# Kernel optimization log

Hardware: AMD Instinct MI355X
Metric: run time of the kernel (lower is better)

The kernel has to match this reference:

```python
"""Two layers of a hybrid diffusion / flow-matching backbone over latent tokens with an un-noised context prefix.

Each layer: adaLN-modulated RMSNorm -> one combined input projection whose columns are split between two
parallel head groups (bidirectional RG-LRU recurrence | gated short convolution over the latent grid) ->
per-group RMSNorm, concatenation, one output projection -> gated residual; then adaLN-modulated RMSNorm ->
squared-ReLU MLP -> gated residual. Context tokens share all layer weights, are modulated by c_ctx, and only
read context; each latent scan starts from the final context state of its direction.

Inputs : x (BATCH, SEQ, D_MODEL), c (BATCH, D_MODEL), ctx (BATCH, CTX_LEN, D_MODEL), c_ctx (D_MODEL,),
         per-layer parameters stacked on a leading DEPTH axis.
Output : latent stream (BATCH, SEQ, D_MODEL) after the final RMSNorm.
"""
import jax, jax.numpy as jnp
from jax import lax

D_MODEL = 1024
BATCH = 8
SEQ = 2048
DEPTH = 2

GRID_W = 64
CTX_LEN = 256
D_LRU = D_MODEL // 2
D_CONV = D_MODEL - D_LRU
LRU_HEADS = 8
LRU_HEAD_DIM = D_LRU // LRU_HEADS
D_IN = 2 * D_LRU + 3 * D_CONV
D_FF = 4 * D_MODEL
LRU_CONV_W = 4
SHORT_CONV_W = 3
RG_C = 8.0
N_MOD = 6
EPS = 1e-6


def _rmsnorm(x, g):
    xf = x.astype(jnp.float32)
    y = xf * lax.rsqrt(jnp.mean(xf * xf, axis=-1, keepdims=True) + EPS)
    return (y * g.astype(jnp.float32)).astype(x.dtype)


def _modulate(h, shift, scale):
    return h * (1 + scale) + shift


def _dwconv1d(v, w, pad_lo, pad_hi):
    return lax.conv_general_dilated(v, w[:, None, :].astype(v.dtype), window_strides=(1,),
                                    padding=[(pad_lo, pad_hi)],
                                    dimension_numbers=('NWC', 'WIO', 'NWC'),
                                    feature_group_count=v.shape[-1])


def _dwconv2d(v, w):
    kh, kw, ch = w.shape
    return lax.conv_general_dilated(v, w[:, :, None, :].astype(v.dtype), window_strides=(1, 1),
                                    padding=[((kh - 1) // 2, kh // 2), ((kw - 1) // 2, kw // 2)],
                                    dimension_numbers=('NHWC', 'HWIO', 'NHWC'),
                                    feature_group_count=ch)


def _combine(e1, e2):
    a1, b1 = e1
    a2, b2 = e2
    return a1 * a2, a2 * b1 + b2


def _linear_scan(a, b, h0, reverse):
    if h0 is not None:
        edge = -1 if reverse else 0
        b = b.at[:, edge].add(a[:, edge] * h0)
    _, h = lax.associative_scan(_combine, (a, b), reverse=reverse, axis=1)
    return h


def _rglru_coeffs(v, w_a, b_a, w_x, b_x, lam):
    vf = v.astype(jnp.float32)
    vh = vf.reshape(vf.shape[:-1] + (LRU_HEADS, LRU_HEAD_DIM))
    r = jax.nn.sigmoid(jnp.einsum('bshd,hde->bshe', vh, w_a.astype(jnp.float32)).reshape(vf.shape)
                       + b_a.astype(jnp.float32))
    i = jax.nn.sigmoid(jnp.einsum('bshd,hde->bshe', vh, w_x.astype(jnp.float32)).reshape(vf.shape)
                       + b_x.astype(jnp.float32))
    log_a = -RG_C * r * jax.nn.softplus(-lam.astype(jnp.float32))
    a = jnp.exp(log_a)
    b = jnp.sqrt(-jnp.expm1(2.0 * log_a)) * (i * vf)
    return a, b


def _token_mixers(h_lat, h_ctx, w_in, conv4_w, conv4_b, gate_a_w, gate_a_b, gate_x_w, gate_x_b,
                  rg_lambda, conv3_w, g_out_lru, g_out_conv, w_out, ctx_out):
    bsz, seq, _ = h_lat.shape
    rows = seq // GRID_W
    dt = h_lat.dtype
    u_lat = h_lat @ w_in
    u_ctx = h_ctx @ (w_in if ctx_out else w_in[:, :D_LRU])

    v_lat = _dwconv1d(u_lat[..., :D_LRU], conv4_w, 1, 2) + conv4_b
    v_ctx = _dwconv1d(u_ctx[..., :D_LRU], conv4_w, 1, 2) + conv4_b
    hs_lat, hs_ctx = [], []
    for d, rev in enumerate((False, True)):
        a_c, b_c = _rglru_coeffs(v_ctx, gate_a_w[d], gate_a_b[d], gate_x_w[d], gate_x_b[d], rg_lambda[d])
        hc = _linear_scan(a_c, b_c, None, rev)
        h0 = hc[:, 0] if rev else hc[:, -1]
        a_l, b_l = _rglru_coeffs(v_lat, gate_a_w[d], gate_a_b[d], gate_x_w[d], gate_x_b[d], rg_lambda[d])
        hs_lat.append(_linear_scan(a_l, b_l, h0, rev))
        if ctx_out:
            hs_ctx.append(hc)
    y_lru_lat = jax.nn.gelu(u_lat[..., D_LRU:2 * D_LRU]) * (hs_lat[0] + hs_lat[1]).astype(dt)

    o = 2 * D_LRU
    xc, bg, cg = u_lat[..., o:o + D_CONV], u_lat[..., o + D_CONV:o + 2 * D_CONV], u_lat[..., o + 2 * D_CONV:]
    half = D_CONV // 2
    v = (cg * xc).reshape(bsz, rows, GRID_W, D_CONV)
    conv_row = _dwconv2d(v[..., :half], conv3_w[None, :, :half])
    conv_col = _dwconv2d(v[..., half:], conv3_w[:, None, half:])
    y_conv_lat = bg * jnp.concatenate([conv_row, conv_col], axis=-1).reshape(bsz, seq, D_CONV)

    out_lat = jnp.concatenate([_rmsnorm(y_lru_lat, g_out_lru), _rmsnorm(y_conv_lat, g_out_conv)], axis=-1) @ w_out
    if not ctx_out:
        return out_lat, None

    y_lru_ctx = jax.nn.gelu(u_ctx[..., D_LRU:2 * D_LRU]) * (hs_ctx[0] + hs_ctx[1]).astype(dt)
    xc_c, bg_c, cg_c = u_ctx[..., o:o + D_CONV], u_ctx[..., o + D_CONV:o + 2 * D_CONV], u_ctx[..., o + 2 * D_CONV:]
    y_conv_ctx = bg_c * _dwconv1d(cg_c * xc_c, conv3_w, 1, 1)
    out_ctx = jnp.concatenate([_rmsnorm(y_lru_ctx, g_out_lru), _rmsnorm(y_conv_ctx, g_out_conv)], axis=-1) @ w_out
    return out_lat, out_ctx


def _sq_relu_mlp(h, w1, w2):
    return jnp.square(jax.nn.relu(h @ w1)) @ w2


def setup_inputs(seed: int = 0) -> dict:
    key = jax.random.key(seed)
    ks = jax.random.split(key, 24)
    f32 = jnp.float32

    def nrm(k, shape, scale):
        return jax.random.normal(k, shape, f32) * scale

    u = jax.random.uniform(ks[13], (DEPTH, 2, D_LRU), f32, 0.9, 0.999)
    a_base = u ** (1.0 / RG_C)
    return {
        'x': nrm(ks[0], (BATCH, SEQ, D_MODEL), 1.0),
        'c': nrm(ks[1], (BATCH, D_MODEL), 1.0),
        'ctx': nrm(ks[2], (BATCH, CTX_LEN, D_MODEL), 1.0),
        'c_ctx': nrm(ks[3], (D_MODEL,), 1.0),
        'ada_w': nrm(ks[4], (DEPTH, D_MODEL, N_MOD * D_MODEL), 0.5 * D_MODEL ** -0.5),
        'ada_b': nrm(ks[5], (DEPTH, N_MOD * D_MODEL), 0.02),
        'norm1_g': 1.0 + nrm(ks[6], (DEPTH, D_MODEL), 0.02),
        'norm2_g': 1.0 + nrm(ks[7], (DEPTH, D_MODEL), 0.02),
        'w_in': nrm(ks[8], (DEPTH, D_MODEL, D_IN), D_MODEL ** -0.5),
        'conv4_w': nrm(ks[9], (DEPTH, LRU_CONV_W, D_LRU), LRU_CONV_W ** -0.5),
        'conv4_b': nrm(ks[10], (DEPTH, D_LRU), 0.02),
        'gate_a_w': nrm(ks[11], (DEPTH, 2, LRU_HEADS, LRU_HEAD_DIM, LRU_HEAD_DIM), LRU_HEAD_DIM ** -0.5),
        'gate_a_b': nrm(ks[12], (DEPTH, 2, D_LRU), 0.02),
        'gate_x_w': nrm(ks[14], (DEPTH, 2, LRU_HEADS, LRU_HEAD_DIM, LRU_HEAD_DIM), LRU_HEAD_DIM ** -0.5),
        'gate_x_b': nrm(ks[15], (DEPTH, 2, D_LRU), 0.02),
        'rg_lambda': jnp.log(a_base) - jnp.log1p(-a_base),
        'conv3_w': nrm(ks[16], (DEPTH, SHORT_CONV_W, D_CONV), SHORT_CONV_W ** -0.5),
        'g_out_lru': 1.0 + nrm(ks[17], (DEPTH, D_LRU), 0.02),
        'g_out_conv': 1.0 + nrm(ks[18], (DEPTH, D_CONV), 0.02),
        'w_out': nrm(ks[19], (DEPTH, D_MODEL, D_MODEL), D_MODEL ** -0.5),
        'w_mlp1': nrm(ks[20], (DEPTH, D_MODEL, D_FF), D_MODEL ** -0.5),
        'w_mlp2': nrm(ks[21], (DEPTH, D_FF, D_MODEL), D_FF ** -0.5),
        'final_g': 1.0 + nrm(ks[22], (D_MODEL,), 0.02),
    }


def reference(x, c, ctx, c_ctx, ada_w, ada_b, norm1_g, norm2_g, w_in, conv4_w, conv4_b, gate_a_w, gate_a_b,
              gate_x_w, gate_x_b, rg_lambda, conv3_w, g_out_lru, g_out_conv, w_out, w_mlp1, w_mlp2, final_g):
    silu_c = jax.nn.silu(c)
    silu_cc = jax.nn.silu(c_ctx)
    for l in range(DEPTH):
        last = l == DEPTH - 1
        mod_lat = (silu_c @ ada_w[l] + ada_b[l])[:, None, :]
        mod_ctx = silu_cc @ ada_w[l] + ada_b[l]
        sh1, sc1, g1, sh2, sc2, g2 = jnp.split(mod_lat, N_MOD, axis=-1)
        sh1c, sc1c, g1c, sh2c, sc2c, g2c = jnp.split(mod_ctx, N_MOD, axis=-1)

        h_lat = _modulate(_rmsnorm(x, norm1_g[l]), sh1, sc1)
        h_ctx = _modulate(_rmsnorm(ctx, norm1_g[l]), sh1c, sc1c)
        mix_lat, mix_ctx = _token_mixers(h_lat, h_ctx, w_in[l], conv4_w[l], conv4_b[l], gate_a_w[l], gate_a_b[l],
                                         gate_x_w[l], gate_x_b[l], rg_lambda[l], conv3_w[l], g_out_lru[l],
                                         g_out_conv[l], w_out[l], not last)
        x = x + g1 * mix_lat
        x = x + g2 * _sq_relu_mlp(_modulate(_rmsnorm(x, norm2_g[l]), sh2, sc2), w_mlp1[l], w_mlp2[l])
        if not last:
            ctx = ctx + g1c * mix_ctx
            ctx = ctx + g2c * _sq_relu_mlp(_modulate(_rmsnorm(ctx, norm2_g[l]), sh2c, sc2c), w_mlp1[l], w_mlp2[l])
    return _rmsnorm(x, final_g)
```

## Files before the change

### kernel.hip

```cpp
#include <hip/hip_runtime.h>
#include <hip/hip_cooperative_groups.h>
#include <cstdio>
#include <cstdint>
namespace cg = cooperative_groups;
namespace pg8 {
#define PG8_LAS __attribute__((address_space(3)))
typedef unsigned short bf16_t;
typedef short bf16x8 __attribute__((ext_vector_type(8)));
typedef float f32x4 __attribute__((ext_vector_type(4)));
typedef unsigned u32x4 __attribute__((ext_vector_type(4)));
constexpr int BM = 256, BK = 64, HALF = 128, HTB = HALF * BK * 2  , STAGE_BYTES = 8 * HTB, NXCD = 8, WGM = 8;

__host__ __device__ __forceinline__ int lds_byte(int r, int c) { const int st = (r >> 4) * 2 + (c >> 5), rr = r & 15, cc = c & 31, ob = rr * 64 + cc * 2; return st * 1024 + (ob ^ (((ob >> 9) & 1) << 5)); }
__host__ __device__ __forceinline__ void stage_rc(int b, int& R, int& C) { const int st = b / 1024, sb = b % 1024, swz = sb ^ (((sb >> 9) & 1) << 5); R = (st >> 1) * 16 + swz / 64; C = (st & 1) * 32 + (swz % 64) / 2; }
__host__ __device__ __forceinline__ int perm32(int rho) { const int n = rho >> 4, i = rho & 15; return 8 * (i >> 2) + 4 * n + (i & 3); }

struct Unit { int pm, pn; };
struct Gemm { const bf16_t* A; const bf16_t* Bt; int M, N, K; };

struct StaticOrder {
    int nM, nN, nwg, G, c;
    __host__ __device__ void init(int M, int N, int G_, int c_) { nM = M / BM; nN = N / BM; nwg = nM * nN; G = G_; c = c_; }
    __host__ __device__ bool next(int i, Unit& u) const {
        const long L = (long)i * G + c; if (L >= nwg) return false;
// ... 331 lines not shown
constexpr int DIN = 2560, DFF = 4096, DL = 512, NMOD = 6144;
constexpr int NCHUNK = MT / 64;
constexpr int NTHREADS = 512;
constexpr int LDS_BYTES = 147456;

constexpr size_t MiB = 1u << 20;
constexpr size_t WS_MOD = 0;
constexpr size_t WS_BIN = WS_MOD + 2 * 9 * 6144 * 4;
constexpr size_t WS_B1  = WS_BIN + 2 * 9 * 2560 * 4;
constexpr size_t WS_LC  = WS_B1 + 2 * 9 * 4096 * 4;
constexpr size_t WS_WG  = WS_LC + 2 * 512 * 8 * 4;
constexpr size_t WS_CS  = WS_WG + 2 * 8 * 4 * 64 * 64 * 2;
constexpr size_t WS_SSQ = WS_CS + (size_t)NCHUNK * 2 * 2 * 512 * 4;
constexpr size_t WS_YSL = WS_SSQ + (size_t)MT * 16 * 4;
constexpr size_t WS_YSC = WS_YSL + (size_t)MT * 8 * 4;
constexpr size_t WS_SMALL_END = WS_YSC + (size_t)MT * 4;
static_assert(WS_SMALL_END <= 8 * MiB, "small tables");
constexpr size_t WS_BAR = 6 * MiB, BAR_ZERO_BYTES = 16384;
constexpr size_t WS_W = 8 * MiB;
constexpr size_t W_LAYER = 23 * MiB, W_IN = 0, W_OUT = 5 * MiB, W_1 = 7 * MiB, W_2 = 15 * MiB;
constexpr size_t WS_XC = 54 * MiB;
constexpr size_t WS_XS = 62 * MiB;
constexpr size_t WS_H = 98 * MiB;
constexpr size_t WS_U = 98 * MiB;
constexpr size_t WS_Y = 188 * MiB;
constexpr size_t WS_END = 242 * MiB;

struct Args { const float* in[23]; float* out; unsigned char* ws; };
enum { I_X = 0, I_C, I_CTX, I_CCTX, I_ADAW, I_ADAB, I_N1G, I_N2G, I_WIN, I_C4W, I_C4B, I_GAW, I_GAB, I_GXW, I_GXB, I_LAM, I_C3W, I_GOL, I_GOC, I_WOUT, I_W1, I_W2, I_FING };

__device__ __forceinline__ float wave_sum(float v) {
#pragma unroll
    for (int o = 1; o < 64; o <<= 1) v += __shfl_xor(v, o);
    return v;
}
__device__ __forceinline__ float sigmoid_f(float x) { return __builtin_amdgcn_rcpf(1.0f + __builtin_amdgcn_exp2f(-1.44269504089f * x)); }
__device__ __forceinline__ float gelu_tanh(float x) { const float z = 0.7978845608f * (x + 0.044715f * x * x * x); return x * sigmoid_f(2.0f * z); }
__device__ __forceinline__ void unpack8(const u32x4 w, float (&f)[8]) {
    f[0] = __uint_as_float(w.x << 16); f[1] = __uint_as_float(w.x & 0xffff0000u); f[2] = __uint_as_float(w.y << 16); f[3] = __uint_as_float(w.y & 0xffff0000u);
    f[4] = __uint_as_float(w.z << 16); f[5] = __uint_as_float(w.z & 0xffff0000u); f[6] = __uint_as_float(w.w << 16); f[7] = __uint_as_float(w.w & 0xffff0000u);
}
__device__ __forceinline__ u32x4 pack8(const float (&f)[8]) { u32x4 w; w.x = cvt_pk_bf16(f[0], f[1]); w.y = cvt_pk_bf16(f[2], f[3]); w.z = cvt_pk_bf16(f[4], f[5]); w.w = cvt_pk_bf16(f[6], f[7]); return w; }

__device__ __forceinline__ void transpose_item(const float* W, int K, int N, bf16_t* WT, const float* ks, LAS float* scr, int item, int lane) {
    const int nblk = N / 32, kb = item / nblk, nb = item % nblk, k0 = 64 * kb, n0 = 32 * nb;
#pragma unroll 8
    for (int i = 0; i < 32; ++i) { const int kk = 2 * i + (lane >> 5); float v = W[(size_t)(k0 + kk) * N + n0 + (lane & 31)]; if (ks) v *= ks[k0 + kk]; scr[kk * 33 + (lane & 31)] = v; }
    asm volatile("s_waitcnt lgkmcnt(0)" ::: "memory");
    const int c = lane & 7;
#pragma unroll
    for (int j = 0; j < 4; ++j) { const int n = (lane >> 3) + 8 * j; const LAS float* s = scr + (8 * c) * 33 + n;
        u32x4 o; o.x = cvt_pk_bf16(s[0 * 33], s[1 * 33]); o.y = cvt_pk_bf16(s[2 * 33], s[3 * 33]); o.z = cvt_pk_bf16(s[4 * 33], s[5 * 33]); o.w = cvt_pk_bf16(s[6 * 33], s[7 * 33]);
        *(u32x4*)(WT + (size_t)(n0 + n) * K + k0 + 8 * c) = o; }
    asm volatile("s_waitcnt lgkmcnt(0)" ::: "memory");
}

__device__ __forceinline__ void gemv9_item(LAS float* Sx, LAS float* red, const float* W, int N, int n0, float* out, const float* addb, int tid) {
    const int lane = tid & 63, wid = tid >> 6;
    float acc[9];
#pragma unroll
    for (int b = 0; b < 9; ++b) acc[b] = 0.f;
    const float* wp = W + (size_t)(wid * 128) * N + n0 + lane;
#pragma unroll 8
    for (int k = 0; k < 128; ++k) {
        const float wv = wp[(size_t)k * N];
        const LAS float* s = Sx + (wid * 128 + k) * 12;
        const f32x4 s0 = *(const LAS f32x4*)s, s1 = *(const LAS f32x4*)(s + 4); const float s8 = s[8];
        acc[0] += s0[0] * wv; acc[1] += s0[1] * wv; acc[2] += s0[2] * wv; acc[3] += s0[3] * wv;
        acc[4] += s1[0] * wv; acc[5] += s1[1] * wv; acc[6] += s1[2] * wv; acc[7] += s1[3] * wv; acc[8] += s8 * wv;
    }
#pragma unroll
    for (int b = 0; b < 9; ++b) red[(wid * 9 + b) * 64 + lane] = acc[b];
    __syncthreads();
    for (int idx = tid; idx < 576; idx += NTHREADS) {
        const int b = idx >> 6, ln = idx & 63; float s = 0.f;
#pragma unroll
        for (int w = 0; w < 8; ++w) s += red[(w * 9 + b) * 64 + ln];
        out[(size_t)b * N + n0 + ln] = s + (addb ? addb[n0 + ln] : 0.f);
    }
    __syncthreads();
}

struct MixP { const bf16_t* U; bf16_t* Y; float* CS; float* YSL; float* YSC; const bf16_t* WG; const float* LC; const float* c4w; const float* c4b; const float* c3w; };

template <bool APPLY>
__device__ __forceinline__ void lru_unit(LAS unsigned char* lds, const MixP& P, int cgi, int h, int tid) {
    const int lane = tid & 63, wid = tid >> 6;
    LAS bf16_t* Vb = (LAS bf16_t*)lds;
    LAS float* Vf = (LAS float*)(lds + 9216);
    LAS float* AF = Vf + 64 * 68; LAS float* BF = AF + 64 * 68; LAS float* AR = BF + 64 * 68; LAS float* BR = AR + 64 * 68;
    const bool is_ctx = cgi >= 256;
    const int row0 = cgi * 64;
    const int bidx = is_ctx ? ((cgi - 256) >> 2) : (cgi >> 5);
    const int j = is_ctx ? ((cgi - 256) & 3) : (cgi & 31);
    const int tseq0 = j * 64, slen = is_ctx ? CTXL : SEQ;
    {
        const int t = tid >> 3, c8 = (tid & 7) * 8, ch = h * 64 + c8;
        float v[8];
        { const f32x4 b0 = *(const f32x4*)(P.c4b + ch), b1 = *(const f32x4*)(P.c4b + ch + 4); v[0] = b0[0]; v[1] = b0[1]; v[2] = b0[2]; v[3] = b0[3]; v[4] = b1[0]; v[5] = b1[1]; v[6] = b1[2]; v[7] = b1[3]; }
#pragma unroll
        for (int k = 0; k < 4; ++k) {
            const int ts = tseq0 + t + k - 1;
            if (ts >= 0 && ts < slen) {
                const u32x4 w = *(const u32x4*)(P.U + (size_t)(row0 + t + k - 1) * DIN + ch);
                float uf[8]; unpack8(w, uf);
                const f32x4 w0 = *(const f32x4*)(P.c4w + k * DL + ch), w1 = *(const f32x4*)(P.c4w + k * DL + ch + 4);
                v[0] += w0[0] * uf[0]; v[1] += w0[1] * uf[1]; v[2] += w0[2] * uf[2]; v[3] += w0[3] * uf[3];
                v[4] += w1[0] * uf[4]; v[5] += w1[1] * uf[5]; v[6] += w1[2] * uf[6]; v[7] += w1[3] * uf[7];
            }
        }
        *(LAS u32x4*)(Vb + t * 72 + c8) = pack8(v);
        *(LAS f32x4*)(Vf + t * 68 + c8) = (f32x4){v[0], v[1], v[2], v[3]};
        *(LAS f32x4*)(Vf + t * 68 + c8 + 4) = (f32x4){v[4], v[5], v[6], v[7]};
    }
    float carry = 0.f;
    if (APPLY && wid < 2) {
        const int dir = wid;
        const float* cs = P.CS + (size_t)dir * 1024 + h * 64 + lane;
        const int cbase = 256 + 4 * bidx, sbase = is_ctx ? cbase : 32 * bidx, sn = is_ctx ? 4 : 32;
        if (dir == 0) {
            if (!is_ctx) for (int c = 0; c < 4; ++c) { const float* p = cs + (size_t)(cbase + c) * 2048; carry = p[0] * carry + p[512]; }
            for (int c = 0; c < j; ++c) { const float* p = cs + (size_t)(sbase + c) * 2048; carry = p[0] * carry + p[512]; }
        } else {
            if (!is_ctx) for (int c = 3; c >= 0; --c) { const float* p = cs + (size_t)(cbase + c) * 2048; carry = p[0] * carry + p[512]; }
            for (int c = sn - 1; c > j; --c) { const float* p = cs + (size_t)(sbase + c) * 2048; carry = p[0] * carry + p[512]; }
        }
    }
    __syncthreads();
    {
        const int fr = lane & 15, fq = lane >> 4, mt = wid >> 1;
        bf16x8 vfrag[2];
#pragma unroll
        for (int ks = 0; ks < 2; ++ks) vfrag[ks] = *(const LAS bf16x8*)(Vb + (16 * mt + fr) * 72 + ks * 32 + fq * 8);
        const bf16_t* wg = P.WG + (size_t)h * 4 * 4096;
        const int t = 16 * mt + fr;
#pragma unroll
        for (int cqi = 0; cqi < 2; ++cqi) {
            const int cq = 2 * (wid & 1) + cqi;
            f32x4 acc[4];
#pragma unroll
            for (int g = 0; g < 4; ++g) {
                acc[g] = (f32x4){0.f, 0.f, 0.f, 0.f};
#pragma unroll
                for (int ks = 0; ks < 2; ++ks) {
                    const bf16x8 wf = *(const bf16x8*)(wg + g * 4096 + (16 * cq + fr) * 64 + ks * 32 + fq * 8);
                    acc[g] = __builtin_amdgcn_mfma_f32_16x16x32_bf16(wf, vfrag[ks], acc[g], 0, 0, 0);
                }
            }
            const int c0 = 16 * cq + 4 * fq;
            const f32x4 vv = *(const LAS f32x4*)(Vf + t * 68 + c0);
            f32x4 af, bf, ar, br;
#pragma unroll
            for (int r = 0; r < 4; ++r) {
                const float* lc = P.LC + (size_t)(h * 64 + c0 + r) * 8;
                const f32x4 l0 = *(const f32x4*)lc, l1 = *(const f32x4*)(lc + 4);
                { const float rr = sigmoid_f(acc[0][r] + l0[0]), ii = sigmoid_f(acc[1][r] + l0[1]); const float a = __builtin_amdgcn_exp2f(-l0[2] * rr);
                  af[r] = a; bf[r] = __builtin_amdgcn_sqrtf(fmaxf(1.0f - a * a, 0.f)) * (ii * vv[r]); }
                { const float rr = sigmoid_f(acc[2][r] + l0[3]), ii = sigmoid_f(acc[3][r] + l1[0]); const float a = __builtin_amdgcn_exp2f(-l1[1] * rr);
                  ar[r] = a; br[r] = __builtin_amdgcn_sqrtf(fmaxf(1.0f - a * a, 0.f)) * (ii * vv[r]); }
            }
            *(LAS f32x4*)(AF + t * 68 + c0) = af; *(LAS f32x4*)(BF + t * 68 + c0) = bf; *(LAS f32x4*)(AR + t * 68 + c0) = ar; *(LAS f32x4*)(BR + t * 68 + c0) = br;
        }
    }
    __syncthreads();
    if (wid < 2) {
        const int dir = wid;
        LAS float* Aa = dir ? AR : AF; LAS float* Bb = dir ? BR : BF;
        float hst = carry, pp = 1.f;
#pragma unroll 8
        for (int s = 0; s < 64; ++s) {
            const int t = dir ? 63 - s : s;
            const float a = Aa[t * 68 + lane], b = Bb[t * 68 + lane];
            hst = a * hst + b;
            if (APPLY) Bb[t * 68 + lane] = hst; else pp *= a;
        }
        if (!APPLY) { float* cs = P.CS + (size_t)cgi * 2048 + dir * 1024 + h * 64 + lane; cs[0] = pp; cs[512] = hst; }
    }
    if (APPLY) {
        __syncthreads();
        const int t = tid >> 3, c8 = (tid & 7) * 8, row = row0 + t;
        const u32x4 gw = *(const u32x4*)(P.U + (size_t)row * DIN + DL + h * 64 + c8);
        float gf[8]; unpack8(gw, gf);
        const f32x4 f0 = *(const LAS f32x4*)(BF + t * 68 + c8), f1 = *(const LAS f32x4*)(BF + t * 68 + c8 + 4);
        const f32x4 r0 = *(const LAS f32x4*)(BR + t * 68 + c8), r1 = *(const LAS f32x4*)(BR + t * 68 + c8 + 4);
        float y[8]; float ss = 0.f;
#pragma unroll
        for (int q = 0; q < 4; ++q) { y[q] = gelu_tanh(gf[q]) * (f0[q] + r0[q]); y[q + 4] = gelu_tanh(gf[q + 4]) * (f1[q] + r1[q]); }
#pragma unroll
        for (int q = 0; q < 8; ++q) ss += y[q] * y[q];
        *(u32x4*)(P.Y + (size_t)row * D + h * 64 + c8) = pack8(y);
        ss += __shfl_xor(ss, 1); ss += __shfl_xor(ss, 2); ss += __shfl_xor(ss, 4);
        if ((tid & 7) == 0) P.YSL[(size_t)row * 8 + h] = ss;
    }
    __syncthreads();
}

__device__ __forceinline__ void conv_unit(const MixP& P, int cgi, int tid) {
    const bool is_ctx = cgi >= 256;
    const int tok = tid >> 3, sub = tid & 7, row = cgi * 64 + tok;
    const int tseq = (is_ctx ? ((cgi - 256) & 3) : (cgi & 31)) * 64 + tok;
    const bf16_t* ur = P.U + (size_t)row * DIN;
    float ss = 0.f;
#pragma unroll 2
    for (int q = 0; q < 8; ++q) {
        const int ch = q * 64 + sub * 8;
        int d; bool vm, vp;
        if (is_ctx) { d = 1; vm = tseq >= 1; vp = tseq + 1 < CTXL; }
        else if (q < 4) { d = 1; vm = tok >= 1; vp = tok < 63; }
        else { d = 64; vm = tseq >= 64; vp = tseq + 64 < SEQ; }
        float acc[8], xa[8], ca[8];
        { unpack8(*(const u32x4*)(ur + 1024 + ch), xa); unpack8(*(const u32x4*)(ur + 2048 + ch), ca);
          const f32x4 w0 = *(const f32x4*)(P.c3w + DL + ch), w1 = *(const f32x4*)(P.c3w + DL + ch + 4);
#pragma unroll
          for (int i = 0; i < 4; ++i) { acc[i] = w0[i] * (xa[i] * ca[i]); acc[i + 4] = w1[i] * (xa[i + 4] * ca[i + 4]); } }
        if (vm) { const bf16_t* un = ur - (size_t)d * DIN; unpack8(*(const u32x4*)(un + 1024 + ch), xa); unpack8(*(const u32x4*)(un + 2048 + ch), ca);
          const f32x4 w0 = *(const f32x4*)(P.c3w + ch), w1 = *(const f32x4*)(P.c3w + ch + 4);
#pragma unroll
          for (int i = 0; i < 4; ++i) { acc[i] += w0[i] * (xa[i] * ca[i]); acc[i + 4] += w1[i] * (xa[i + 4] * ca[i + 4]); } }
        if (vp) { const bf16_t* un = ur + (size_t)d * DIN; unpack8(*(const u32x4*)(un + 1024 + ch), xa); unpack8(*(const u32x4*)(un + 2048 + ch), ca);
          const f32x4 w0 = *(const f32x4*)(P.c3w + 2 * DL + ch), w1 = *(const f32x4*)(P.c3w + 2 * DL + ch + 4);
#pragma unroll
          for (int i = 0; i < 4; ++i) { acc[i] += w0[i] * (xa[i] * ca[i]); acc[i + 4] += w1[i] * (xa[i + 4] * ca[i + 4]); } }
        float bg[8]; unpack8(*(const u32x4*)(ur + 1536 + ch), bg);
#pragma unroll
        for (int i = 0; i < 8; ++i) { acc[i] *= bg[i]; ss += acc[i] * acc[i]; }
        *(u32x4*)(P.Y + (size_t)row * D + DL + ch) = pack8(acc);
    }
    ss += __shfl_xor(ss, 1); ss += __shfl_xor(ss, 2); ss += __shfl_xor(ss, 4);
    if (sub == 0) P.YSC[row] = ss;
}

__global__ void __launch_bounds__(NTHREADS, 2) fwd_megakernel(Args args) {
    extern __shared__ __attribute__((aligned(16))) unsigned char lds_raw[];
    LAS unsigned char* lds = (LAS unsigned char*)lds_raw;
    const int tid = threadIdx.x, lane = tid & 63, wid = __builtin_amdgcn_readfirstlane(tid >> 6);
    const int G = gridDim.x, bx = blockIdx.x;
    unsigned char* ws = args.ws;
    float* MOD = (float*)(ws + WS_MOD); float* BIN = (float*)(ws + WS_BIN); float* B1 = (float*)(ws + WS_B1); float* LC = (float*)(ws + WS_LC);
    bf16_t* WG = (bf16_t*)(ws + WS_WG); float* CS = (float*)(ws + WS_CS); float* SSQ = (float*)(ws + WS_SSQ); float* YSL = (float*)(ws + WS_YSL); float* YSC = (float*)(ws + WS_YSC);
    float* XC = (float*)(ws + WS_XC); bf16_t* XS = (bf16_t*)(ws + WS_XS); bf16_t* HB = (bf16_t*)(ws + WS_H); bf16_t* U = (bf16_t*)(ws + WS_U); bf16_t* Y = (bf16_t*)(ws + WS_Y);
    const int gw = bx * 8 + wid, NGW = G * 8;
    volatile LAS unsigned* bst = (volatile LAS unsigned*)(lds + 131072 + 64);
    if (tid < 2) bst[tid] = 0u;
    __syncthreads();
    const XcdBarrier bar = xcd_barrier_post((unsigned*)(ws + WS_BAR), bst);
#define GRID_BAR() xcd_barrier(bar)

    {
        LAS float* Sx = (LAS float*)lds; LAS float* red = (LAS float*)(lds + 49152);
        bool loaded = false;
        for (int it = bx; it < 2 * (NMOD / 64); it += G) {
            if (!loaded) {
                for (int idx = tid; idx < 9 * 1024; idx += NTHREADS) { const int b = idx >> 10, k = idx & 1023; const float c = b < 8 ? args.in[I_C][b * 1024 + k] : args.in[I_CCTX][k]; Sx[k * 12 + b] = c * sigmoid_f(c); }
                __syncthreads(); loaded = true;
            }
            const int l = it / (NMOD / 64), n0 = (it % (NMOD / 64)) * 64;
            gemv9_item(Sx, red, args.in[I_ADAW] + (size_t)l * D * NMOD, NMOD, n0, MOD + (size_t)l * 9 * NMOD, args.in[I_ADAB] + (size_t)l * NMOD, tid);
        }
        __syncthreads();
        LAS float* scr = (LAS float*)(lds + wid * 16384);
        constexpr int T_IN = (D / 64) * (DIN / 32), T_OUT = (D / 64) * (D / 32), T_1 = (D / 64) * (DFF / 32), T_2 = (DFF / 64) * (D / 32), T_L = T_IN + T_OUT + T_1 + T_2;
        for (int it = gw; it < 2 * T_L; it += NGW) {
            const int l = it / T_L; int r = it % T_L;
            bf16_t* wl = (bf16_t*)(ws + WS_W + (size_t)l * W_LAYER);
            if (r < T_IN) { transpose_item(args.in[I_WIN] + (size_t)l * D * DIN, D, DIN, (bf16_t*)((unsigned char*)wl + W_IN), nullptr, scr, r, lane); continue; } r -= T_IN;
            if (r < T_OUT) {
                const int kb = r / (D / 32); const float* ks = kb < 8 ? args.in[I_GOL] + (size_t)l * DL : args.in[I_GOC] + (size_t)l * DL - DL;
                transpose_item(args.in[I_WOUT] + (size_t)l * D * D, D, D, (bf16_t*)((unsigned char*)wl + W_OUT), ks, scr, r, lane); continue; } r -= T_OUT;
            if (r < T_1) { transpose_item(args.in[I_W1] + (size_t)l * D * DFF, D, DFF, (bf16_t*)((unsigned char*)wl + W_1), nullptr, scr, r, lane); continue; } r -= T_1;
            transpose_item(args.in[I_W2] + (size_t)l * DFF * D, DFF, D, (bf16_t*)((unsigned char*)wl + W_2), nullptr, scr, r, lane);
        }
        for (int idx = bx * NTHREADS + tid; idx < 2 * 8 * 4 * 64 * 64; idx += G * NTHREADS) {
            const int d = idx & 63, e = (idx >> 6) & 63, g = (idx >> 12) & 3, h = (idx >> 14) & 7, l = idx >> 17;
            const float* src = (g & 1) ? args.in[I_GXW] : args.in[I_GAW];
            const float v = src[((size_t)((l * 2 + (g >> 1)) * 8 + h) * 64 + d) * 64 + e];
            WG[idx] = (bf16_t)(cvt_pk_bf16(v, 0.f) & 0xffffu);
        }
        for (int idx = bx * NTHREADS + tid; idx < 2 * DL; idx += G * NTHREADS) {
            const int l = idx / DL, ch = idx % DL; float* lc = LC + (size_t)idx * 8;
            const float lf = args.in[I_LAM][(l * 2 + 0) * DL + ch], lr = args.in[I_LAM][(l * 2 + 1) * DL + ch];
            lc[0] = args.in[I_GAB][(l * 2 + 0) * DL + ch]; lc[1] = args.in[I_GXB][(l * 2 + 0) * DL + ch]; lc[2] = 8.0f * log1pf(expf(-lf)) * 1.44269504089f;
            lc[3] = args.in[I_GAB][(l * 2 + 1) * DL + ch]; lc[4] = args.in[I_GXB][(l * 2 + 1) * DL + ch]; lc[5] = 8.0f * log1pf(expf(-lr)) * 1.44269504089f;
            lc[6] = 0.f; lc[7] = 0.f;
        }
    }
    cg::this_grid().sync();
    {
        LAS float* Sx = (LAS float*)lds; LAS float* red = (LAS float*)(lds + 49152);
        constexpr int NI_IN = DIN / 64, NI_1 = DFF / 64, NI_L = NI_IN + NI_1;
        for (int it = bx; it < 2 * NI_L; it += G) {
            const int l = it / NI_L, r = it % NI_L; const bool is1 = r >= NI_IN;
            const float* sh = MOD + (size_t)l * 9 * NMOD + (is1 ? 3 * D : 0);
            __syncthreads();
            for (int idx = tid; idx < 9 * 1024; idx += NTHREADS) { const int b = idx >> 10, k = idx & 1023; Sx[k * 12 + b] = sh[(size_t)b * NMOD + k]; }
            __syncthreads();
            if (!is1) gemv9_item(Sx, red, args.in[I_WIN] + (size_t)l * D * DIN, DIN, r * 64, BIN + (size_t)l * 9 * DIN, nullptr, tid);
            else gemv9_item(Sx, red, args.in[I_W1] + (size_t)l * D * DFF, DFF, (r - NI_IN) * 64, B1 + (size_t)l * 9 * DFF, nullptr, tid);
        }
        for (int m = gw; m < MT; m += NGW) {
            const bool lat = m < ML; const int b = lat ? m / SEQ : 8;
            const float* xr = lat ? args.in[I_X] + (size_t)m * D : args.in[I_CTX] + (size_t)(m - ML) * D;
            const float* sc = MOD + (size_t)b * NMOD + D; const float* ng = args.in[I_N1G];
            float s = 0.f;
#pragma unroll
            for (int q = 0; q < 4; ++q) {
                const int c = q * 256 + lane * 4;
                const f32x4 v = *(const f32x4*)(xr + c), g = *(const f32x4*)(ng + c), sv = *(const f32x4*)(sc + c);
                s += (v[0] * v[0] + v[1] * v[1]) + (v[2] * v[2] + v[3] * v[3]);
                const f32x4 z = v * (g * (sv + 1.0f));
                unsigned long long o = (unsigned long long)cvt_pk_bf16(z[0], z[1]) | ((unsigned long long)cvt_pk_bf16(z[2], z[3]) << 32);
                *(unsigned long long*)(XS + (size_t)m * D + c) = o;
            }
            s = wave_sum(s);
            if (lane < 16) SSQ[(size_t)m * 16 + lane] = lane == 0 ? s : 0.f;
        }
    }
    GRID_BAR();

#pragma nounroll
    for (int l = 0; l < 2; ++l) {
        const bool lastl = (l == 1);
        const float* modl = MOD + (size_t)l * 9 * NMOD;
        const unsigned char* wl = ws + WS_W + (size_t)l * W_LAYER;
        const int nMall = lastl ? 64 : 72;
        {
            pg8::Gemm g{XS, (const bf16_t*)(wl + W_IN), MT, DIN, D};
            pg8::Order S; S.init(nMall, DIN / 256, G, bx, 64, lastl ? 16 : 0);
            pg8::EpiLin<0> E{U, DIN, BIN + (size_t)l * 9 * DIN, DIN, SSQ};
            pg8::gemm_phase<pg8::EpiLin<0>, pg8::Order, true, true>(lds, g, S, E);
        }
        GRID_BAR();
        MixP P{U, Y, CS, YSL, YSC, WG + (size_t)l * 8 * 4 * 4096, LC + (size_t)l * DL * 8, args.in[I_C4W] + (size_t)l * 4 * DL, args.in[I_C4B] + (size_t)l * DL, args.in[I_C3W] + (size_t)l * 3 * DL};
        {
            const int n_lru = NCHUNK * 8, n_conv = lastl ? 256 : NCHUNK;
            int mtid = threadIdx.x; asm volatile("" : "+v"(mtid));
            for (int it = bx; it < n_lru + n_conv; it += G) {
                if (it < n_lru) lru_unit<false>(lds, P, it >> 3, it & 7, mtid);
                else conv_unit(P, it - n_lru, mtid);
            }
        }
        GRID_BAR();
        {
            const int n_lru = (lastl ? 256 : NCHUNK) * 8;
            int mtid = threadIdx.x; asm volatile("" : "+v"(mtid));
            for (int it = bx; it < n_lru; it += G) lru_unit<true>(lds, P, it >> 3, it & 7, mtid);
        }
        GRID_BAR();
        {
            pg8::Gemm g{Y, (const bf16_t*)(wl + W_OUT), MT, D, D};
            pg8::Order S; S.init(nMall, D / 256, G, bx, 0, 0);
            pg8::EpiRes<true> E{l == 0 ? args.in[I_X] : args.out, l == 0 ? args.in[I_CTX] : XC, args.out, XC, modl + 2 * D, modl + 4 * D, args.in[I_N2G] + (size_t)l * D, XS, SSQ, YSL, YSC};
            pg8::gemm_phase<pg8::EpiRes<true>, pg8::Order, true, true>(lds, g, S, E);
        }
        GRID_BAR();
        {
            pg8::Gemm g{XS, (const bf16_t*)(wl + W_1), MT, DFF, D};
            pg8::Order S; S.init(nMall, DFF / 256, G, bx, 0, 0);
            pg8::EpiLin<1> E{HB, DFF, B1 + (size_t)l * 9 * DFF, DFF, SSQ};
            pg8::gemm_phase<pg8::EpiLin<1>, pg8::Order, true, true>(lds, g, S, E);
        }
        GRID_BAR();
        {
            pg8::Gemm g{HB, (const bf16_t*)(wl + W_2), MT, D, DFF};
            pg8::Order S; S.init(nMall, D / 256, G, bx, 0, 0);
            const float* nsc = lastl ? nullptr : (MOD + (size_t)(l + 1) * 9 * NMOD + D);
            pg8::EpiRes<false> E{args.out, XC, args.out, XC, modl + 5 * D, nsc, args.in[I_N1G] + (size_t)(lastl ? 0 : (l + 1)) * D, XS, SSQ, YSL, YSC};
            pg8::gemm_phase<pg8::EpiRes<false>, pg8::Order, true, true>(lds, g, S, E);
        }
        GRID_BAR();
    }
    int flane = lane; asm volatile("" : "+v"(flane));
    for (int m = gw; m < ML; m += NGW) {
        const f32x4 a = *(const f32x4*)(SSQ + (size_t)m * 16), b = *(const f32x4*)(SSQ + (size_t)m * 16 + 4), c = *(const f32x4*)(SSQ + (size_t)m * 16 + 8), d = *(const f32x4*)(SSQ + (size_t)m * 16 + 12);
        const float s = (((a[0] + a[1]) + (a[2] + a[3])) + ((b[0] + b[1]) + (b[2] + b[3]))) + (((c[0] + c[1]) + (c[2] + c[3])) + ((d[0] + d[1]) + (d[2] + d[3])));
        const float rs = 1.0f / sqrtf(s * (1.0f / 1024.0f) + pg8::RMS_EPS);
        float* xr = args.out + (size_t)m * D;
#pragma unroll
        for (int q = 0; q < 4; ++q) { const int cc = q * 256 + flane * 4; const f32x4 v = *(const f32x4*)(xr + cc), g = *(const f32x4*)(args.in[I_FING] + cc); *(f32x4*)(xr + cc) = v * rs * g; }
    }
}

extern "C" void kernel_launch(void* const* d_in, const int* in_sizes, int n_in, void* d_out, int out_size, void* d_ws, size_t ws_size, hipStream_t stream) {
    static int grid_blocks = 0;
    if (grid_blocks == 0) {
        if (n_in != 23 || out_size != ML * D || ws_size < WS_END) { fprintf(stderr, "kernel_launch: unexpected problem (n_in %d out %d ws %zu)\n", n_in, out_size, ws_size); grid_blocks = -1; return; }
        int dev = 0, cus = 0, per_cu = 0;
        hipGetDevice(&dev);
        hipDeviceGetAttribute(&cus, hipDeviceAttributeMultiprocessorCount, dev);
        if (hipFuncSetAttribute((const void*)fwd_megakernel, hipFuncAttributeMaxDynamicSharedMemorySize, LDS_BYTES) != hipSuccess) { fprintf(stderr, "kernel_launch: hipFuncSetAttribute failed\n"); grid_blocks = -1; return; }
        if (hipOccupancyMaxActiveBlocksPerMultiprocessor(&per_cu, (const void*)fwd_megakernel, NTHREADS, LDS_BYTES) != hipSuccess || per_cu < 1) { fprintf(stderr, "kernel_launch: occupancy query failed (%d)\n", per_cu); per_cu = 1; }
        (void)hipGetLastError();
        grid_blocks = cus * 1;
        fprintf(stderr, "kernel_launch: cus %d per_cu %d grid %d\n", cus, per_cu, grid_blocks);
    }
    if (grid_blocks < 0) return;
    if (hipMemsetAsync((unsigned char*)d_ws + WS_BAR, 0, BAR_ZERO_BYTES, stream) != hipSuccess) { fprintf(stderr, "kernel_launch: memset failed\n"); return; }
    Args a{};
    for (int i = 0; i < 23; ++i) a.in[i] = (const float*)d_in[i];
    a.out = (float*)d_out; a.ws = (unsigned char*)d_ws;
    void* kargs[] = {&a};
    hipError_t e = hipLaunchCooperativeKernel((const void*)fwd_megakernel, dim3(grid_blocks), dim3(NTHREADS), kargs, LDS_BYTES, stream);
    if (e != hipSuccess) fprintf(stderr, "kernel_launch: cooperative launch failed: %s (grid %d)\n", hipGetErrorString(e), grid_blocks);
}
```

Measured before the change: 1.685 ms.

## Parallelize LRU chunk scan across all waves and prefetch taps across units

The per-unit LRU routine becomes a persistent phase loop. The head's gate weights and conv/LC constants are kept in registers and LDS while the head stays the same. The next unit's conv taps are prefetched during the current unit. The 64-step serial scan on two waves is replaced by an 8-wave segmented scan with an LDS combine. Carry-in prefix terms are gathered in parallel across waves instead of walked serially. The conv unit now uses branchless masked loads with deeper unroll, and conv units run after the LRU units instead of sharing one loop. The cost is more registers, more LDS use and more barriers.

```diff
diff --git a/kernel.hip b/kernel.hip
--- a/kernel.hip
+++ b/kernel.hip
@@ -437,117 +437,172 @@
 }
 
 struct MixP { const bf16_t* U; bf16_t* Y; float* CS; float* YSL; float* YSC; const bf16_t* WG; const float* LC; const float* c4w; const float* c4b; const float* c3w; };
-
+__device__ __forceinline__ void lru_load_taps(const bf16_t* U, int cgi, int h, int t1, int c8, u32x4 (&un)[4]) {
+    const bool is_ctx = cgi >= 256;
+    const int j = is_ctx ? ((cgi - 256) & 3) : (cgi & 31), slen = is_ctx ? CTXL : SEQ, ts0 = j * 64 + t1;
+    const bf16_t* base = U + (size_t)(cgi * 64 + t1) * DIN + h * 64 + c8;
+#pragma unroll
+    for (int k = 0; k < 4; ++k) { const int ts = ts0 + k - 1; const int d = (ts >= 0 && ts < slen) ? (k - 1) : 0; un[k] = *(const u32x4*)(base + (ptrdiff_t)d * DIN); }
+}
+
+#define LBAR() do { asm volatile("s_waitcnt lgkmcnt(0)" ::: "memory"); __builtin_amdgcn_s_barrier(); asm volatile("" ::: "memory"); } while (0)
 template <bool APPLY>
-__device__ __forceinline__ void lru_unit(LAS unsigned char* lds, const MixP& P, int cgi, int h, int tid) {
+__device__ __forceinline__ void lru_phase(LAS unsigned char* lds, const MixP& P, int n_units, int bx, int G, int tid) {
     const int lane = tid & 63, wid = tid >> 6;
     LAS bf16_t* Vb = (LAS bf16_t*)lds;
     LAS float* Vf = (LAS float*)(lds + 9216);
     LAS float* AF = Vf + 64 * 68; LAS float* BF = AF + 64 * 68; LAS float* AR = BF + 64 * 68; LAS float* BR = AR + 64 * 68;
-    const bool is_ctx = cgi >= 256;
-    const int row0 = cgi * 64;
-    const int bidx = is_ctx ? ((cgi - 256) >> 2) : (cgi >> 5);
-    const int j = is_ctx ? ((cgi - 256) & 3) : (cgi & 31);
-    const int tseq0 = j * 64, slen = is_ctx ? CTXL : SEQ;
-    {
-        const int t = tid >> 3, c8 = (tid & 7) * 8, ch = h * 64 + c8;
-        float v[8];
-        { const f32x4 b0 = *(const f32x4*)(P.c4b + ch), b1 = *(const f32x4*)(P.c4b + ch + 4); v[0] = b0[0]; v[1] = b0[1]; v[2] = b0[2]; v[3] = b0[3]; v[4] = b1[0]; v[5] = b1[1]; v[6] = b1[2]; v[7] = b1[3]; }
-#pragma unroll
-        for (int k = 0; k < 4; ++k) {
-            const int ts = tseq0 + t + k - 1;
-            if (ts >= 0 && ts < slen) {
-                const u32x4 w = *(const u32x4*)(P.U + (size_t)(row0 + t + k - 1) * DIN + ch);
-                float uf[8]; unpack8(w, uf);
-                const f32x4 w0 = *(const f32x4*)(P.c4w + k * DL + ch), w1 = *(const f32x4*)(P.c4w + k * DL + ch + 4);
+    LAS float* C4 = BR + 64 * 68;
+    LAS float* LCs = C4 + 320;
+    LAS float* SEG = LCs + 512;
+    LAS float* LBC = SEG + 2048;
+    const int t1 = tid >> 3, c8 = (tid & 7) * 8;
+    const int fr = lane & 15, fq = lane >> 4, mt = wid >> 1, tt = 16 * mt + fr;
+    int hcur = -1;
+    bf16x8 wf[2][4][2];
+    u32x4 un[4];
+    int it = bx;
+    if (it < n_units) lru_load_taps(P.U, it >> 3, it & 7, t1, c8, un);
+    for (; it < n_units; it += G) {
+        const int cgi = it >> 3, h = it & 7;
+        const bool is_ctx = cgi >= 256;
+        const int row0 = cgi * 64;
+        const int bidx = is_ctx ? ((cgi - 256) >> 2) : (cgi >> 5);
+        const int j = is_ctx ? ((cgi - 256) & 3) : (cgi & 31);
+        const int tseq0 = j * 64, slen = is_ctx ? CTXL : SEQ;
+        if (h != hcur) {
+            hcur = h;
+            const bf16_t* wg = P.WG + (size_t)h * 4 * 4096;
+#pragma unroll
+            for (int cqi = 0; cqi < 2; ++cqi)
+#pragma unroll
+                for (int g = 0; g < 4; ++g)
+#pragma unroll
+                    for (int ks = 0; ks < 2; ++ks) wf[cqi][g][ks] = *(const bf16x8*)(wg + g * 4096 + (16 * (2 * (wid & 1) + cqi) + fr) * 64 + ks * 32 + fq * 8);
+            if (tid < 320) { const int k = tid >> 6, c = tid & 63; C4[tid] = k < 4 ? P.c4w[k * DL + h * 64 + c] : P.c4b[h * 64 + c]; }
+            LCs[tid] = P.LC[(size_t)h * 512 + tid];
+            __syncthreads();
+        }
+        u32x4 gn = (u32x4){0u, 0u, 0u, 0u};
+        float lp[2][5], lh[2][5];
+        if (APPLY) {
+            gn = *(const u32x4*)(P.U + (size_t)(row0 + t1) * DIN + DL + h * 64 + c8);
+            const int cbase = 256 + 4 * bidx, sbase = is_ctx ? cbase : 32 * bidx, sn = is_ctx ? 4 : 32;
+#pragma unroll
+            for (int d = 0; d < 2; ++d)
+#pragma unroll
+                for (int e = 0; e < 5; ++e) {
+                    const int s = 5 * wid + e;
+                    int id; bool valid;
+                    if (s < 4) { id = cbase + (d == 0 ? s : 3 - s); valid = !is_ctx; }
+                    else { const int c = d == 0 ? (s - 4) : (sn - 1 - (s - 4)); valid = (s < 36) && (d == 0 ? (c < j) : (c > j)); id = sbase + (valid ? c : j); }
+                    const float* p = P.CS + (size_t)id * 2048 + d * 1024 + h * 64 + lane;
+                    const float pv = p[0], hv = p[512];
+                    lp[d][e] = valid ? pv : 1.f; lh[d][e] = valid ? hv : 0.f;
+                }
+        }
+        {
+            float v[8];
+            { const f32x4 b0 = *(const LAS f32x4*)(C4 + 256 + c8), b1 = *(const LAS f32x4*)(C4 + 256 + c8 + 4); v[0] = b0[0]; v[1] = b0[1]; v[2] = b0[2]; v[3] = b0[3]; v[4] = b1[0]; v[5] = b1[1]; v[6] = b1[2]; v[7] = b1[3]; }
+#pragma unroll
+            for (int k = 0; k < 4; ++k) {
+                const int ts = tseq0 + t1 + k - 1;
+                const float msk = (ts >= 0 && ts < slen) ? 1.f : 0.f;
+                float uf[8]; unpack8(un[k], uf);
+                const f32x4 w0 = *(const LAS f32x4*)(C4 + k * 64 + c8) * msk, w1 = *(const LAS f32x4*)(C4 + k * 64 + c8 + 4) * msk;
                 v[0] += w0[0] * uf[0]; v[1] += w0[1] * uf[1]; v[2] += w0[2] * uf[2]; v[3] += w0[3] * uf[3];
                 v[4] += w1[0] * uf[4]; v[5] += w1[1] * uf[5]; v[6] += w1[2] * uf[6]; v[7] += w1[3] * uf[7];
             }
-        }
-        *(LAS u32x4*)(Vb + t * 72 + c8) = pack8(v);
-        *(LAS f32x4*)(Vf + t * 68 + c8) = (f32x4){v[0], v[1], v[2], v[3]};
-        *(LAS f32x4*)(Vf + t * 68 + c8 + 4) = (f32x4){v[4], v[5], v[6], v[7]};
-    }
-    float carry = 0.f;
-    if (APPLY && wid < 2) {
-        const int dir = wid;
-        const float* cs = P.CS + (size_t)dir * 1024 + h * 64 + lane;
-        const int cbase = 256 + 4 * bidx, sbase = is_ctx ? cbase : 32 * bidx, sn = is_ctx ? 4 : 32;
-        if (dir == 0) {
-            if (!is_ctx) for (int c = 0; c < 4; ++c) { const float* p = cs + (size_t)(cbase + c) * 2048; carry = p[0] * carry + p[512]; }
-            for (int c = 0; c < j; ++c) { const float* p = cs + (size_t)(sbase + c) * 2048; carry = p[0] * carry + p[512]; }
-        } else {
-            if (!is_ctx) for (int c = 3; c >= 0; --c) { const float* p = cs + (size_t)(cbase + c) * 2048; carry = p[0] * carry + p[512]; }
-            for (int c = sn - 1; c > j; --c) { const float* p = cs + (size_t)(sbase + c) * 2048; carry = p[0] * carry + p[512]; }
-        }
-    }
-    __syncthreads();
-    {
-        const int fr = lane & 15, fq = lane >> 4, mt = wid >> 1;
-        bf16x8 vfrag[2];
-#pragma unroll
-        for (int ks = 0; ks < 2; ++ks) vfrag[ks] = *(const LAS bf16x8*)(Vb + (16 * mt + fr) * 72 + ks * 32 + fq * 8);
-        const bf16_t* wg = P.WG + (size_t)h * 4 * 4096;
-        const int t = 16 * mt + fr;
-#pragma unroll
-        for (int cqi = 0; cqi < 2; ++cqi) {
-            const int cq = 2 * (wid & 1) + cqi;
-            f32x4 acc[4];
-#pragma unroll
-            for (int g = 0; g < 4; ++g) {
-                acc[g] = (f32x4){0.f, 0.f, 0.f, 0.f};
-#pragma unroll
-                for (int ks = 0; ks < 2; ++ks) {
-                    const bf16x8 wf = *(const bf16x8*)(wg + g * 4096 + (16 * cq + fr) * 64 + ks * 32 + fq * 8);
-                    acc[g] = __builtin_amdgcn_mfma_f32_16x16x32_bf16(wf, vfrag[ks], acc[g], 0, 0, 0);
+            *(LAS u32x4*)(Vb + t1 * 72 + c8) = pack8(v);
+            *(LAS f32x4*)(Vf + t1 * 68 + c8) = (f32x4){v[0], v[1], v[2], v[3]};
+            *(LAS f32x4*)(Vf + t1 * 68 + c8 + 4) = (f32x4){v[4], v[5], v[6], v[7]};
+        }
+        if (it + G < n_units) lru_load_taps(P.U, (it + G) >> 3, (it + G) & 7, t1, c8, un);
+        if (APPLY) {
+#pragma unroll
+            for (int d = 0; d < 2; ++d) {
+                float cp = 1.f, chh = 0.f;
+#pragma unroll
+                for (int e = 0; e < 5; ++e) { chh = lp[d][e] * chh + lh[d][e]; cp *= lp[d][e]; }
+                LBC[(d * 8 + wid) * 128 + lane] = cp; LBC[(d * 8 + wid) * 128 + 64 + lane] = chh;
+            }
+        }
+        LBAR();
+        {
+            bf16x8 vfrag[2];
+#pragma unroll
+            for (int ks = 0; ks < 2; ++ks) vfrag[ks] = *(const LAS bf16x8*)(Vb + tt * 72 + ks * 32 + fq * 8);
+#pragma unroll
+            for (int cqi = 0; cqi < 2; ++cqi) {
+                const int cq = 2 * (wid & 1) + cqi;
+                f32x4 acc[4];
+#pragma unroll
+                for (int g = 0; g < 4; ++g) {
+                    acc[g] = (f32x4){0.f, 0.f, 0.f, 0.f};
+#pragma unroll
+                    for (int ks = 0; ks < 2; ++ks) acc[g] = __builtin_amdgcn_mfma_f32_16x16x32_bf16(wf[cqi][g][ks], vfrag[ks], acc[g], 0, 0, 0);
                 }
-            }
-            const int c0 = 16 * cq + 4 * fq;
-            const f32x4 vv = *(const LAS f32x4*)(Vf + t * 68 + c0);
-            f32x4 af, bf, ar, br;
-#pragma unroll
-            for (int r = 0; r < 4; ++r) {
-                const float* lc = P.LC + (size_t)(h * 64 + c0 + r) * 8;
-                const f32x4 l0 = *(const f32x4*)lc, l1 = *(const f32x4*)(lc + 4);
-                { const float rr = sigmoid_f(acc[0][r] + l0[0]), ii = sigmoid_f(acc[1][r] + l0[1]); const float a = __builtin_amdgcn_exp2f(-l0[2] * rr);
-                  af[r] = a; bf[r] = __builtin_amdgcn_sqrtf(fmaxf(1.0f - a * a, 0.f)) * (ii * vv[r]); }
-                { const float rr = sigmoid_f(acc[2][r] + l0[3]), ii = sigmoid_f(acc[3][r] + l1[0]); const float a = __builtin_amdgcn_exp2f(-l1[1] * rr);
-                  ar[r] = a; br[r] = __builtin_amdgcn_sqrtf(fmaxf(1.0f - a * a, 0.f)) * (ii * vv[r]); }
-            }
-            *(LAS f32x4*)(AF + t * 68 + c0) = af; *(LAS f32x4*)(BF + t * 68 + c0) = bf; *(LAS f32x4*)(AR + t * 68 + c0) = ar; *(LAS f32x4*)(BR + t * 68 + c0) = br;
-        }
-    }
-    __syncthreads();
-    if (wid < 2) {
-        const int dir = wid;
-        LAS float* Aa = dir ? AR : AF; LAS float* Bb = dir ? BR : BF;
-        float hst = carry, pp = 1.f;
-#pragma unroll 8
-        for (int s = 0; s < 64; ++s) {
-            const int t = dir ? 63 - s : s;
-            const float a = Aa[t * 68 + lane], b = Bb[t * 68 + lane];
-            hst = a * hst + b;
-            if (APPLY) Bb[t * 68 + lane] = hst; else pp *= a;
-        }
-        if (!APPLY) { float* cs = P.CS + (size_t)cgi * 2048 + dir * 1024 + h * 64 + lane; cs[0] = pp; cs[512] = hst; }
-    }
-    if (APPLY) {
-        __syncthreads();
-        const int t = tid >> 3, c8 = (tid & 7) * 8, row = row0 + t;
-        const u32x4 gw = *(const u32x4*)(P.U + (size_t)row * DIN + DL + h * 64 + c8);
-        float gf[8]; unpack8(gw, gf);
-        const f32x4 f0 = *(const LAS f32x4*)(BF + t * 68 + c8), f1 = *(const LAS f32x4*)(BF + t * 68 + c8 + 4);
-        const f32x4 r0 = *(const LAS f32x4*)(BR + t * 68 + c8), r1 = *(const LAS f32x4*)(BR + t * 68 + c8 + 4);
-        float y[8]; float ss = 0.f;
-#pragma unroll
-        for (int q = 0; q < 4; ++q) { y[q] = gelu_tanh(gf[q]) * (f0[q] + r0[q]); y[q + 4] = gelu_tanh(gf[q + 4]) * (f1[q] + r1[q]); }
-#pragma unroll
-        for (int q = 0; q < 8; ++q) ss += y[q] * y[q];
-        *(u32x4*)(P.Y + (size_t)row * D + h * 64 + c8) = pack8(y);
-        ss += __shfl_xor(ss, 1); ss += __shfl_xor(ss, 2); ss += __shfl_xor(ss, 4);
-        if ((tid & 7) == 0) P.YSL[(size_t)row * 8 + h] = ss;
-    }
-    __syncthreads();
+                const int c0 = 16 * cq + 4 * fq;
+                const f32x4 vv = *(const LAS f32x4*)(Vf + tt * 68 + c0);
+                f32x4 af, bf, ar, br;
+#pragma unroll
+                for (int r = 0; r < 4; ++r) {
+                    const f32x4 l0 = *(const LAS f32x4*)(LCs + (c0 + r) * 8), l1 = *(const LAS f32x4*)(LCs + (c0 + r) * 8 + 4);
+                    { const float rr = sigmoid_f(acc[0][r] + l0[0]), ii = sigmoid_f(acc[1][r] + l0[1]); const float a = __builtin_amdgcn_exp2f(-l0[2] * rr);
+                      af[r] = a; bf[r] = __builtin_amdgcn_sqrtf(fmaxf(1.0f - a * a, 0.f)) * (ii * vv[r]); }
+                    { const float rr = sigmoid_f(acc[2][r] + l0[3]), ii = sigmoid_f(acc[3][r] + l1[0]); const float a = __builtin_amdgcn_exp2f(-l1[1] * rr);
+                      ar[r] = a; br[r] = __builtin_amdgcn_sqrtf(fmaxf(1.0f - a * a, 0.f)) * (ii * vv[r]); }
+                }
+                *(LAS f32x4*)(AF + tt * 68 + c0) = af; *(LAS f32x4*)(BF + tt * 68 + c0) = bf; *(LAS f32x4*)(AR + tt * 68 + c0) = ar; *(LAS f32x4*)(BR + tt * 68 + c0) = br;
+            }
+        }
+        LBAR();
+        {
+            float aF[8], bF[8], aR[8], bR[8];
+#pragma unroll
+            for (int i = 0; i < 8; ++i) { const int o = (8 * wid + i) * 68 + lane; aF[i] = AF[o]; bF[i] = BF[o]; aR[i] = AR[o]; bR[i] = BR[o]; }
+            float pf = 1.f, hf = 0.f, pr = 1.f, hr = 0.f;
+#pragma unroll
+            for (int i = 0; i < 8; ++i) { hf = aF[i] * hf + bF[i]; pf *= aF[i]; hr = aR[7 - i] * hr + bR[7 - i]; pr *= aR[7 - i]; }
+            SEG[(0 * 8 + wid) * 128 + lane] = pf; SEG[(0 * 8 + wid) * 128 + 64 + lane] = hf; SEG[(1 * 8 + wid) * 128 + lane] = pr; SEG[(1 * 8 + wid) * 128 + 64 + lane] = hr;
+            LBAR();
+            if (APPLY) {
+                float sp[8], sh[8], rp[8], rh[8];
+#pragma unroll
+                for (int v = 0; v < 8; ++v) { sp[v] = SEG[(0 * 8 + v) * 128 + lane]; sh[v] = SEG[(0 * 8 + v) * 128 + 64 + lane]; rp[v] = SEG[(1 * 8 + v) * 128 + lane]; rh[v] = SEG[(1 * 8 + v) * 128 + 64 + lane]; }
+                float cf = 0.f, cr = 0.f;
+#pragma unroll
+                for (int v = 0; v < 8; ++v) { cf = LBC[(0 * 8 + v) * 128 + lane] * cf + LBC[(0 * 8 + v) * 128 + 64 + lane]; cr = LBC[(1 * 8 + v) * 128 + lane] * cr + LBC[(1 * 8 + v) * 128 + 64 + lane]; }
+#pragma unroll
+                for (int v = 0; v < 8; ++v) { if (v < wid) cf = sp[v] * cf + sh[v]; if (7 - v > wid) cr = rp[7 - v] * cr + rh[7 - v]; }
+#pragma unroll
+                for (int i = 0; i < 8; ++i) { cf = aF[i] * cf + bF[i]; bF[i] = cf; cr = aR[7 - i] * cr + bR[7 - i]; bR[7 - i] = cr; }
+#pragma unroll
+                for (int i = 0; i < 8; ++i) { const int o = (8 * wid + i) * 68 + lane; BF[o] = bF[i]; BR[o] = bR[i]; }
+            } else if (wid < 2) {
+                float pp = 1.f, hh = 0.f;
+#pragma unroll
+                for (int v = 0; v < 8; ++v) { const int sv = wid == 0 ? v : 7 - v; const float p = SEG[(wid * 8 + sv) * 128 + lane], q = SEG[(wid * 8 + sv) * 128 + 64 + lane]; hh = p * hh + q; pp *= p; }
+                float* cs = P.CS + (size_t)cgi * 2048 + wid * 1024 + h * 64 + lane; cs[0] = pp; cs[512] = hh;
+            }
+        }
+        if (APPLY) {
+            LBAR();
+            const int row = row0 + t1;
+            float gf[8]; unpack8(gn, gf);
+            const f32x4 f0 = *(const LAS f32x4*)(BF + t1 * 68 + c8), f1 = *(const LAS f32x4*)(BF + t1 * 68 + c8 + 4);
+            const f32x4 r0 = *(const LAS f32x4*)(BR + t1 * 68 + c8), r1 = *(const LAS f32x4*)(BR + t1 * 68 + c8 + 4);
+            float y[8]; float ss = 0.f;
+#pragma unroll
+            for (int q = 0; q < 4; ++q) { y[q] = gelu_tanh(gf[q]) * (f0[q] + r0[q]); y[q + 4] = gelu_tanh(gf[q + 4]) * (f1[q] + r1[q]); }
+#pragma unroll
+            for (int q = 0; q < 8; ++q) ss += y[q] * y[q];
+            *(u32x4*)(P.Y + (size_t)row * D + h * 64 + c8) = pack8(y);
+            ss += __shfl_xor(ss, 1); ss += __shfl_xor(ss, 2); ss += __shfl_xor(ss, 4);
+            if ((tid & 7) == 0) P.YSL[(size_t)row * 8 + h] = ss;
+        }
+        LBAR();
+    }
 }
 
 __device__ __forceinline__ void conv_unit(const MixP& P, int cgi, int tid) {
@@ -556,27 +611,31 @@
     const int tseq = (is_ctx ? ((cgi - 256) & 3) : (cgi & 31)) * 64 + tok;
     const bf16_t* ur = P.U + (size_t)row * DIN;
     float ss = 0.f;
-#pragma unroll 2
+#pragma unroll 4
     for (int q = 0; q < 8; ++q) {
         const int ch = q * 64 + sub * 8;
         int d; bool vm, vp;
         if (is_ctx) { d = 1; vm = tseq >= 1; vp = tseq + 1 < CTXL; }
         else if (q < 4) { d = 1; vm = tok >= 1; vp = tok < 63; }
         else { d = 64; vm = tseq >= 64; vp = tseq + 64 < SEQ; }
+        const bf16_t* um = ur - (vm ? (ptrdiff_t)d * DIN : 0); const bf16_t* up = ur + (vp ? (ptrdiff_t)d * DIN : 0);
+        const u32x4 xc0 = *(const u32x4*)(ur + 1024 + ch), cc0 = *(const u32x4*)(ur + 2048 + ch), xm0 = *(const u32x4*)(um + 1024 + ch), cm0 = *(const u32x4*)(um + 2048 + ch);
+        const u32x4 xp0 = *(const u32x4*)(up + 1024 + ch), cp0 = *(const u32x4*)(up + 2048 + ch), bg0 = *(const u32x4*)(ur + 1536 + ch);
+        const float mm = vm ? 1.f : 0.f, mp = vp ? 1.f : 0.f;
         float acc[8], xa[8], ca[8];
-        { unpack8(*(const u32x4*)(ur + 1024 + ch), xa); unpack8(*(const u32x4*)(ur + 2048 + ch), ca);
+        { unpack8(xc0, xa); unpack8(cc0, ca);
           const f32x4 w0 = *(const f32x4*)(P.c3w + DL + ch), w1 = *(const f32x4*)(P.c3w + DL + ch + 4);
 #pragma unroll
           for (int i = 0; i < 4; ++i) { acc[i] = w0[i] * (xa[i] * ca[i]); acc[i + 4] = w1[i] * (xa[i + 4] * ca[i + 4]); } }
-        if (vm) { const bf16_t* un = ur - (size_t)d * DIN; unpack8(*(const u32x4*)(un + 1024 + ch), xa); unpack8(*(const u32x4*)(un + 2048 + ch), ca);
-          const f32x4 w0 = *(const f32x4*)(P.c3w + ch), w1 = *(const f32x4*)(P.c3w + ch + 4);
+        { unpack8(xm0, xa); unpack8(cm0, ca);
+          const f32x4 w0 = *(const f32x4*)(P.c3w + ch) * mm, w1 = *(const f32x4*)(P.c3w + ch + 4) * mm;
 #pragma unroll
           for (int i = 0; i < 4; ++i) { acc[i] += w0[i] * (xa[i] * ca[i]); acc[i + 4] += w1[i] * (xa[i + 4] * ca[i + 4]); } }
-        if (vp) { const bf16_t* un = ur + (size_t)d * DIN; unpack8(*(const u32x4*)(un + 1024 + ch), xa); unpack8(*(const u32x4*)(un + 2048 + ch), ca);
-          const f32x4 w0 = *(const f32x4*)(P.c3w + 2 * DL + ch), w1 = *(const f32x4*)(P.c3w + 2 * DL + ch + 4);
+        { unpack8(xp0, xa); unpack8(cp0, ca);
+          const f32x4 w0 = *(const f32x4*)(P.c3w + 2 * DL + ch) * mp, w1 = *(const f32x4*)(P.c3w + 2 * DL + ch + 4) * mp;
 #pragma unroll
           for (int i = 0; i < 4; ++i) { acc[i] += w0[i] * (xa[i] * ca[i]); acc[i + 4] += w1[i] * (xa[i + 4] * ca[i + 4]); } }
-        float bg[8]; unpack8(*(const u32x4*)(ur + 1536 + ch), bg);
+        float bg[8]; unpack8(bg0, bg);
 #pragma unroll
         for (int i = 0; i < 8; ++i) { acc[i] *= bg[i]; ss += acc[i] * acc[i]; }
         *(u32x4*)(P.Y + (size_t)row * D + DL + ch) = pack8(acc);
@@ -598,8 +657,8 @@
     volatile LAS unsigned* bst = (volatile LAS unsigned*)(lds + 131072 + 64);
     if (tid < 2) bst[tid] = 0u;
     __syncthreads();
-    const XcdBarrier bar = xcd_barrier_post((unsigned*)(ws + WS_BAR), bst);
-#define GRID_BAR() xcd_barrier(bar)
+    (void)xcd_barrier_post((unsigned*)(ws + WS_BAR), bst);
+#define GRID_BAR() do { XcdBarrier b_; b_.bar = (unsigned*)(ws + WS_BAR); b_.x = xb_xcc_id(); b_.st = bst; xcd_barrier(b_); } while (0)
 
     {
         LAS float* Sx = (LAS float*)lds; LAS float* red = (LAS float*)(lds + 49152);
@@ -689,16 +748,14 @@
         {
             const int n_lru = NCHUNK * 8, n_conv = lastl ? 256 : NCHUNK;
             int mtid = threadIdx.x; asm volatile("" : "+v"(mtid));
-            for (int it = bx; it < n_lru + n_conv; it += G) {
-                if (it < n_lru) lru_unit<false>(lds, P, it >> 3, it & 7, mtid);
-                else conv_unit(P, it - n_lru, mtid);
-            }
+            lru_phase<false>(lds, P, n_lru, bx, G, mtid);
+            for (int it = bx; it < n_conv; it += G) conv_unit(P, it, mtid);
         }
         GRID_BAR();
         {
             const int n_lru = (lastl ? 256 : NCHUNK) * 8;
             int mtid = threadIdx.x; asm volatile("" : "+v"(mtid));
-            for (int it = bx; it < n_lru; it += G) lru_unit<true>(lds, P, it >> 3, it & 7, mtid);
+            lru_phase<true>(lds, P, n_lru, bx, G, mtid);
         }
         GRID_BAR();
         {
@@ -724,7 +781,7 @@
         }
         GRID_BAR();
     }
-    int flane = lane; asm volatile("" : "+v"(flane));
+    int flane = threadIdx.x; asm volatile("" : "+v"(flane)); flane &= 63;
     for (int m = gw; m < ML; m += NGW) {
         const f32x4 a = *(const f32x4*)(SSQ + (size_t)m * 16), b = *(const f32x4*)(SSQ + (size_t)m * 16 + 4), c = *(const f32x4*)(SSQ + (size_t)m * 16 + 8), d = *(const f32x4*)(SSQ + (size_t)m * 16 + 12);
         const float s = (((a[0] + a[1]) + (a[2] + a[3])) + ((b[0] + b[1]) + (b[2] + b[3]))) + (((c[0] + c[1]) + (c[2] + c[3])) + ((d[0] + d[1]) + (d[2] + d[3])));
```

Result: faster. 1.413 ms (-16.1%).
